# Kernel optimization log

Hardware: AMD Instinct MI355X
Metric: run time of the kernel (lower is better)

## Reference

```python
import math
import jax, jax.numpy as jnp
from jax import lax
import numpy as np

D_MODEL = 2048
BATCH = 4
SEQ = 4096
DEPTH = 4

MIX_WIDTH = D_MODEL // 2
N_BRANCH = 4
Q_BLOCK = 128
DA_QK_DIM = 64
DA_V_DIM = 2 * DA_QK_DIM
DA_HEADS = MIX_WIDTH // DA_V_DIM
HG_DK = 128
HG_DV = 128
HG_HEADS = MIX_WIDTH // HG_DK
HG_CHUNK = 64
RW_HEAD = 64
RW_HEADS = MIX_WIDTH // RW_HEAD
RW_W_RANK = 64
RW_A_RANK = 64
RW_V_RANK = 32
RW_LN_EPS = 64e-5
SB_DIM = 128
SB_HEADS = MIX_WIDTH // SB_DIM
REL_BUCKETS = 32
REL_MAX_DIST = 128
LN_EPS = 1e-5
RMS_EPS = 1e-6
DEEPNORM_ALPHA = (2 * DEPTH) ** 0.25
DEEPNORM_BETA = (8 * DEPTH) ** -0.25

RW_MIX = 3 * MIX_WIDTH + RW_W_RANK + RW_A_RANK
COL_SIZES = (
    DA_HEADS * 2 * DA_QK_DIM, DA_HEADS * 2 * DA_QK_DIM, DA_HEADS * DA_V_DIM, MIX_WIDTH,
    HG_HEADS * HG_DK, HG_HEADS * HG_DK, HG_HEADS * HG_DV, MIX_WIDTH,
    RW_MIX, MIX_WIDTH,
    SB_HEADS * SB_DIM, SB_HEADS * SB_DIM, SB_HEADS * SB_DIM, MIX_WIDTH,
    N_BRANCH * D_MODEL,
)
IN_COLS = sum(COL_SIZES)
SPLIT_POINTS = tuple(int(c) for c in np.cumsum(COL_SIZES)[:-1])
RW_SPLITS = (MIX_WIDTH, 2 * MIX_WIDTH, 3 * MIX_WIDTH, 3 * MIX_WIDTH + RW_W_RANK)
MERGE_SPLITS = tuple(D_MODEL * i for i in range(1, N_BRANCH))


def layer_norm(x, g, b, eps=LN_EPS):
    xf = x.astype(jnp.float32)
    mu = jnp.mean(xf, -1, keepdims=True)
    var = jnp.mean(jnp.square(xf - mu), -1, keepdims=True)
    return ((xf - mu) * lax.rsqrt(var + eps) * g + b).astype(x.dtype)


def rms_norm(x, g, eps=RMS_EPS):
    xf = x.astype(jnp.float32)
    return (xf * lax.rsqrt(jnp.mean(xf * xf, -1, keepdims=True) + eps) * g).astype(x.dtype)


def token_shift(z):
    return jnp.pad(z[:, :-1], ((0, 0), (1, 0), (0, 0)))


def t5_bucket(dist):
    max_exact = REL_BUCKETS // 2
    n = jnp.maximum(dist, 0)
    nf = jnp.maximum(n, 1).astype(jnp.float32)
    large = max_exact + (jnp.log(nf / max_exact) / math.log(REL_MAX_DIST / max_exact)
                         * (REL_BUCKETS - max_exact)).astype(jnp.int32)
    large = jnp.minimum(large, REL_BUCKETS - 1)
    return jnp.where(n < max_exact, n, large)


def diff_attention(q, k, v, rel_table, lam, subln_g, layer):
    B, S, H, _, Dk = q.shape
    Dv = v.shape[-1]
    lam_init = 0.8 - 0.6 * math.exp(-0.3 * layer)
    lamf = lam.astype(jnp.float32)
    lam_full = jnp.exp(jnp.sum(lamf[0] * lamf[1])) - jnp.exp(jnp.sum(lamf[2] * lamf[3])) + lam_init
    nb = S // Q_BLOCK
    qb = q.reshape(B, nb, Q_BLOCK, H, 2, Dk).transpose(1, 0, 2, 3, 4, 5)
    kpos = jnp.arange(S)
    scale = Dk ** -0.5

    def block(args):
        qi, bi = args
        qpos = bi * Q_BLOCK + jnp.arange(Q_BLOCK)
        dist = qpos[:, None] - kpos[None, :]
        bias = rel_table[t5_bucket(dist)].astype(jnp.float32).transpose(2, 0, 1)
        s = jnp.einsum('bqhmd,bkhmd->bhmqk', qi, k).astype(jnp.float32) * scale + bias[None, :, None]
        s = jnp.where((dist >= 0)[None, None, None], s, -jnp.inf)
        p = jax.nn.softmax(s, axis=-1)
        a = p[:, :, 0] - lam_full * p[:, :, 1]
        return jnp.einsum('bhqk,bkhd->bqhd', a.astype(v.dtype), v)

    o = lax.map(block, (qb, jnp.arange(nb)))
    o = o.transpose(1, 0, 2, 3, 4).reshape(B, S, H, Dv)
    o = rms_norm(o, subln_g) * (1.0 - lam_init)
    return o.reshape(B, S, H * Dv)


def hgrn2_chunked(q, log_f, k, i):
    B, S, H, Dk = q.shape
    Dv = i.shape[-1]
    nc = S // HG_CHUNK
    f32 = jnp.float32

    def to_chunks(t):
        return t.astype(f32).reshape(B, nc, HG_CHUNK, H, t.shape[-1]).transpose(1, 0, 3, 2, 4)

    causal = jnp.tril(jnp.ones((HG_CHUNK, HG_CHUNK), dtype=bool))[:, :, None]

    def step(state, xs):
        qc, lfc, kc, ic = xs
        b = jnp.cumsum(lfc, axis=2)
        inter = jnp.einsum('bhcd,bhde->bhce', qc * jnp.exp(b), state)
        diff = b[:, :, :, None, :] - b[:, :, None, :, :]
        decay = jnp.exp(jnp.where(causal, diff, -jnp.inf))
        scores = jnp.sum(qc[:, :, :, None, :] * decay * kc[:, :, None, :, :], axis=-1)
        intra = jnp.einsum('bhts,bhse->bhte', scores, ic)
        b_last = b[:, :, -1:, :]
        state = (jnp.exp(b_last[:, :, 0, :])[..., None] * state
                 + jnp.einsum('bhsd,bhse->bhde', kc * jnp.exp(b_last - b), ic))
        return state, inter + intra

    state0 = jnp.zeros((B, H, Dk, Dv), f32)
    _, o = lax.scan(step, state0, (to_chunks(q), to_chunks(log_f), to_chunks(k), to_chunks(i)))
    return o.transpose(1, 0, 3, 2, 4).reshape(B, S, H, Dv)


def rwkv7_scan(r, w, k, v, a, b):
    B, S, H, N = r.shape

    def step(state, xs):
        rt, wt, kt, vt, at, bt = xs
        sa = jnp.einsum('bhvk,bhk->bhv', state, at)
        state = state * wt[:, :, None, :] + sa[..., None] * bt[:, :, None, :] + vt[..., None] * kt[:, :, None, :]
        return state, jnp.einsum('bhvk,bhk->bhv', state, rt)

    xs = tuple(t.transpose(1, 0, 2, 3) for t in (r, w, k, v, a, b))
    _, o = lax.scan(step, jnp.zeros((B, H, N, N), jnp.float32), xs)
    return o.transpose(1, 0, 2, 3)


def rwkv7_branch(zm, zg, v_gate_logit, v_first, mu, w0, w2, a0, a2, k_k, k_a, r_k, lnx_g, lnx_b):
    B, S, _ = zm.shape
    dt = zm.dtype
    f32 = jnp.float32
    zm = (zm + (token_shift(zm) - zm) * mu).astype(f32)
    r, k, v, wd, ad = jnp.split(zm, RW_SPLITS, axis=-1)
    w_log = -jax.nn.softplus(-(w0 + jnp.tanh(wd) @ w2)) - 0.5
    decay = jnp.exp(-jnp.exp(w_log))
    a = jax.nn.sigmoid(a0 + ad @ a2)
    if v_first is None:
        v_first = v
    else:
        v = v + (v_first - v) * jax.nn.sigmoid(v_gate_logit.astype(f32))

    def hd(t):
        return t.reshape(B, S, RW_HEADS, RW_HEAD)

    kk = hd(k * k_k)
    kk = kk / jnp.maximum(jnp.sqrt(jnp.sum(kk * kk, -1, keepdims=True)), 1e-12)
    k = k * (1.0 + (a - 1.0) * k_a)
    rh, kh, vh, ah = hd(r), hd(k), hd(v), hd(a)
    o = rwkv7_scan(rh, hd(decay), kh, vh, -kk, kk * ah)
    mu_o = jnp.mean(o, -1, keepdims=True)
    var_o = jnp.mean(jnp.square(o - mu_o), -1, keepdims=True)
    g_h = lnx_g.reshape(RW_HEADS, RW_HEAD)
    b_h = lnx_b.reshape(RW_HEADS, RW_HEAD)
    o = (o - mu_o) * lax.rsqrt(var_o + RW_LN_EPS) * g_h + b_h
    o = o + jnp.sum(rh * kh * r_k, -1, keepdims=True) * vh
    y = o.reshape(B, S, MIX_WIDTH).astype(dt) * jax.nn.silu(zg)
    return y, v_first


def stick_breaking_attention(q, k, v):
    B, S, H, D = q.shape
    nb = S // Q_BLOCK
    qb = q.reshape(B, nb, Q_BLOCK, H, D).transpose(1, 0, 2, 3, 4)
    kpos = jnp.arange(S)
    scale = D ** -0.5

    def block(args):
        qi, bi = args
        qpos = bi * Q_BLOCK + jnp.arange(Q_BLOCK)
        strict = (qpos[:, None] > kpos[None, :])[None, None]
        z = jnp.einsum('bqhd,bkhd->bhqk', qi, k).astype(jnp.float32) * scale
        log_beta = jax.nn.log_sigmoid(z)
        log_keep = jnp.where(strict, jax.nn.log_sigmoid(-z), 0.0)
        between = lax.cumsum(log_keep, axis=3, reverse=True) - log_keep
        wgt = jnp.where(strict, jnp.exp(log_beta + between), 0.0)
        return jnp.einsum('bhqk,bkhd->bqhd', wgt.astype(v.dtype), v)

    o = lax.map(block, (qb, jnp.arange(nb)))
    return o.transpose(1, 0, 2, 3, 4).reshape(B, S, H * D)


def setup_inputs(seed: int = 0) -> dict:
    key = jax.random.key(seed)
    ks = jax.random.split(key, 32)
    nrm = jax.random.normal
    f32 = jnp.float32
    L1 = DEPTH - 1
    return {
        'x': nrm(ks[0], (BATCH, SEQ, D_MODEL), f32),
        'w_in': nrm(ks[1], (DEPTH, D_MODEL, IN_COLS), f32) * D_MODEL ** -0.5,
        'rel_bias': nrm(ks[2], (REL_BUCKETS, DA_HEADS), f32) * 0.5,
        'da_lambda': nrm(ks[3], (DEPTH, 4, DA_QK_DIM), f32) * 0.1,
        'da_subln': 1.0 + 0.02 * nrm(ks[4], (DEPTH, DA_V_DIM), f32),
        'hg_lower': nrm(ks[5], (DEPTH, HG_HEADS * HG_DK), f32) * 0.5,
        'hg_norm': 1.0 + 0.02 * nrm(ks[6], (DEPTH, HG_DV), f32),
        'rw_mu': jax.random.uniform(ks[7], (DEPTH, RW_MIX), f32),
        'rw_w0': jax.random.uniform(ks[8], (DEPTH, MIX_WIDTH), f32, -6.0, -1.0),
        'rw_w2': nrm(ks[9], (DEPTH, RW_W_RANK, MIX_WIDTH), f32) * 0.1 * RW_W_RANK ** -0.5,
        'rw_a0': nrm(ks[10], (DEPTH, MIX_WIDTH), f32) * 0.1,
        'rw_a2': nrm(ks[11], (DEPTH, RW_A_RANK, MIX_WIDTH), f32) * 0.5 * RW_A_RANK ** -0.5,
        'rw_v1': nrm(ks[12], (L1, D_MODEL, RW_V_RANK), f32) * D_MODEL ** -0.5,
        'rw_v_mu': jax.random.uniform(ks[13], (L1, RW_V_RANK), f32),
        'rw_v0': 1.0 + 0.1 * nrm(ks[14], (L1, MIX_WIDTH), f32),
        'rw_v2': nrm(ks[15], (L1, RW_V_RANK, MIX_WIDTH), f32) * 0.5 * RW_V_RANK ** -0.5,
        'rw_kk': 0.85 + 0.05 * nrm(ks[16], (DEPTH, MIX_WIDTH), f32),
        'rw_ka': 1.0 + 0.05 * nrm(ks[17], (DEPTH, MIX_WIDTH), f32),
        'rw_rk': nrm(ks[18], (DEPTH, RW_HEADS, RW_HEAD), f32) * 0.1,
        'rw_lnx_g': 1.0 + 0.02 * nrm(ks[19], (DEPTH, MIX_WIDTH), f32),
        'rw_lnx_b': 0.02 * nrm(ks[20], (DEPTH, MIX_WIDTH), f32),
        'w_branch': nrm(ks[21], (DEPTH, N_BRANCH, MIX_WIDTH, D_MODEL), f32) * MIX_WIDTH ** -0.5,
        'w_out': nrm(ks[22], (DEPTH, D_MODEL, D_MODEL), f32) * D_MODEL ** -0.5 * DEEPNORM_BETA,
        'ln_g': 1.0 + 0.02 * nrm(ks[23], (DEPTH, D_MODEL), f32),
        'ln_b': 0.02 * nrm(ks[24], (DEPTH, D_MODEL), f32),
    }


def reference(x, w_in, rel_bias, da_lambda, da_subln, hg_lower, hg_norm, rw_mu, rw_w0, rw_w2, rw_a0,
              rw_a2, rw_v1, rw_v_mu, rw_v0, rw_v2, rw_kk, rw_ka, rw_rk, rw_lnx_g, rw_lnx_b,
              w_branch, w_out, ln_g, ln_b):
    B, S, _ = x.shape
    f32 = jnp.float32
    lbs = jnp.cumsum(jax.nn.softmax(hg_lower.astype(f32), axis=0), axis=0)
    lbs = lbs - lbs[0:1]
    h = x
    v_first = None
    for l in range(DEPTH):
        z = h @ w_in[l]
        (a_q, a_k, a_v, a_g, h_q, h_f, h_i, h_g, r_mix, r_g,
         s_q, s_k, s_v, s_g, m_g) = jnp.split(z, SPLIT_POINTS, axis=-1)

        y_a = diff_attention(a_q.reshape(B, S, DA_HEADS, 2, DA_QK_DIM), a_k.reshape(B, S, DA_HEADS, 2, DA_QK_DIM),
                             a_v.reshape(B, S, DA_HEADS, DA_V_DIM), rel_bias, da_lambda[l], da_subln[l], l)
        y_a = y_a * jax.nn.silu(a_g)

        lb = lbs[l]
        zf = h_f.astype(f32)
# ... rest of the reference not shown
```

## Files before the change

kernel.hip:

```cpp
#ifdef EMU
#include "emu.h"
#else
#include <hip/hip_runtime.h>
#include <cstdio>
#include <cstdint>
#endif

#ifndef CFG_D_MODEL
#define CFG_D_MODEL 2048
#endif
#ifndef CFG_BATCH
#define CFG_BATCH 4
#endif
#ifndef CFG_SEQ
#define CFG_SEQ 4096
#endif
#ifndef CFG_DEPTH
#define CFG_DEPTH 4
#endif
constexpr int D = CFG_D_MODEL, NB = CFG_BATCH, S = CFG_SEQ, L = CFG_DEPTH, MIX = D / 2, M = NB * S;
constexpr int AH = MIX / 128, HH = MIX / 128, RH = MIX / 64, SH = MIX / 128;
constexpr int RW_MIX = 3 * MIX + 128;
constexpr int C_AQ = 0, C_AK = MIX, C_AV = 2 * MIX, C_AG = 3 * MIX, C_HQ = 4 * MIX, C_HF = 5 * MIX, C_HI = 6 * MIX, C_HG = 7 * MIX;
constexpr int C_RM = 8 * MIX, C_RG = C_RM + RW_MIX, C_SQ = C_RG + MIX, C_SK = C_SQ + MIX, C_SV = C_SK + MIX, C_SG = C_SV + MIX, C_MG = C_SG + MIX;
// ... 86 lines not shown
DI unsigned f2u(float f) { return __builtin_bit_cast(unsigned, f); }
#endif
#ifdef EMU
#define SCHED_FENCE()
#else
#define SCHED_FENCE() __builtin_amdgcn_sched_barrier(0)
#endif
typedef LAS char* lptr;
#ifdef EMU
DI int TID() { return (int)threadIdx.x; }
#else
DI int TID() { int t = (int)threadIdx.x; asm volatile("" : "+v"(t)); return t; }
#endif
DI float bf2f(bf16_t v) { return u2f(((unsigned)v) << 16); }
DI bf16_t f2bf(float f) { unsigned u = f2u(f); return (bf16_t)((u + 0x7fffu + ((u >> 16) & 1u)) >> 16); }
DI unsigned pk2(float lo, float hi) { return (unsigned)f2bf(lo) | ((unsigned)f2bf(hi) << 16); }
DI float bflo(unsigned w) { return u2f(w << 16); }
DI float bfhi(unsigned w) { return u2f(w & 0xffff0000u); }
DI float fexp(float x) { return ex2(x * LOG2E); }
DI float flog(float x) { return lg2(x) * LN2; }
DI float fsigmoid(float x) { return frcp(1.f + fexp(-x)); }
DI float fsilu(float x) { return x * fsigmoid(x); }
DI float fsoftplus(float x) { return fmaxf(x, 0.f) + flog(1.f + fexp(-fabsf(x))); }
DI int crow(int i, int h) { return (i & 3) + 8 * (i >> 2) + 4 * h; }
DI bf16x8 pack8(float a0, float a1, float a2, float a3, float a4, float a5, float a6, float a7) {
    u32x4 w; w.x = pk2(a0, a1); w.y = pk2(a2, a3); w.z = pk2(a4, a5); w.w = pk2(a6, a7); return __builtin_bit_cast(bf16x8, w);
}
DI bf16x8 cat4(s16x4 lo, s16x4 hi) { return __builtin_shufflevector(lo, hi, 0, 1, 2, 3, 4, 5, 6, 7); }

struct Params {
    const float* in[25];
// ... 304 lines not shown
      for (size_t i = gt; i < (size_t)L * MIX * 32; i += NGT) { const int j = (int)(i % 32); const int c = (int)((i / 32) % MIX); const int l = (int)(i / ((size_t)32 * MIX));
          V2T[i] = (l > 0) ? f2bf(p->in[I_V2][((size_t)(l - 1) * 32 + j) * MIX + c]) : (bf16_t)0; } }
    if (blockIdx.x == 0) {
        float* LAM = (float*)(p->ws + SM_LAM); float* LB = (float*)(p->ws + SM_LB); float* BT = (float*)(p->ws + SM_BT);
        if (tid < L) { const float* lm = p->in[I_LAM] + (size_t)tid * 256; float s1 = 0.f, s2 = 0.f;
            for (int i = 0; i < 64; ++i) { s1 += lm[i] * lm[64 + i]; s2 += lm[128 + i] * lm[192 + i]; }
            const float li = 0.8f - 0.6f * expf(-0.3f * (float)tid); LAM[tid] = expf(s1) - expf(s2) + li; LAM[L + tid] = li; }
        for (int c = tid; c < MIX; c += 512) { float mx = -1e30f; for (int l = 0; l < L; ++l) mx = fmaxf(mx, p->in[I_HGLOW][(size_t)l * MIX + c]);
            float den = 0.f; for (int l = 0; l < L; ++l) den += expf(p->in[I_HGLOW][(size_t)l * MIX + c] - mx);
            float cum = 0.f; for (int l = 0; l < L; ++l) { if (l > 0) cum += expf(p->in[I_HGLOW][(size_t)l * MIX + c] - mx) / den;
                LB[(size_t)l * MIX + c] = cum; LB[(size_t)(L + l) * MIX + c] = (l > 0) ? logf(cum) : -1e30f; LB[(size_t)(2 * L + l) * MIX + c] = log1pf(-cum); } }
        for (int i = tid; i < AH * 132; i += 512) { const int h = i / 132, d = i % 132; const int bk = (d >= 128) ? 31 : t5_bucket(d); BT[i] = p->in[I_REL][bk * AH + h] * LOG2E; }
    }
}
constexpr int ATT_KSTR = 272, ATT_VSTR = 320;
constexpr int ATT_K_OFF = 0, ATT_V_OFF = 64 * ATT_KSTR, ATT_BT_OFF = ATT_V_OFF + 64 * ATT_VSTR, ATT_X_OFF = 40960;
struct KVRegs { u32x4 k[2], v[2]; };
DI void load_kv(KVRegs& rg, const bf16_t* Z, size_t row0, int kcol, int vcol, int tid) {
#pragma unroll
    for (int i = 0; i < 2; ++i) { const int pc = tid + 512 * i, row = pc >> 4, c16 = pc & 15;
        rg.k[i] = *(const u32x4*)(Z + (row0 + row) * ZLD + kcol + c16 * 8);
        rg.v[i] = *(const u32x4*)(Z + (row0 + row) * ZLD + vcol + c16 * 8); }
}
DI void store_kv(const KVRegs& rg, lptr lds, int tid) {
#pragma unroll
    for (int i = 0; i < 2; ++i) { const int pc = tid + 512 * i, row = pc >> 4, c16 = pc & 15;
        *(LAS u32x4*)(lds + ATT_K_OFF + row * ATT_KSTR + c16 * 16) = rg.k[i];
        *(LAS u32x4*)(lds + ATT_V_OFF + row * ATT_VSTR + c16 * 16) = rg.v[i]; }
}
DI void pv_acc(f32x16 (&o)[4], const f32x16& pt, lptr lds, int kh, int lane) {
    const int hh = lane >> 5, gsub = (lane >> 4) & 1, i16 = lane & 15, qq = i16 >> 2, pp = i16 & 3;
#pragma unroll
    for (int s = 0; s < 2; ++s) {
        const bf16x8 pb = pack8(pt[8 * s], pt[8 * s + 1], pt[8 * s + 2], pt[8 * s + 3], pt[8 * s + 4], pt[8 * s + 5], pt[8 * s + 6], pt[8 * s + 7]);
        const lptr vrow = lds + ATT_V_OFF + (32 * kh + 16 * s + 4 * hh + qq) * ATT_VSTR + gsub * 32 + pp * 8;
#pragma unroll
        for (int db = 0; db < 4; ++db) {
            const s16x4 lo = TR_READ(vrow + db * 64), hi = TR_READ(vrow + 8 * ATT_VSTR + db * 64);
            o[db] = MFMA32(cat4(lo, hi), pb, o[db]); }
    }
}
DI void phase_att_a(KP p, int layer, lptr lds, int unit) {
    const int tid = TID(), lane = tid & 63, wid = RFL(tid >> 6), r = lane & 31, hh = lane >> 5;
    constexpr int NQB = S / 128;
    const int qb = NQB - 1 - (unit % NQB), bh = unit / NQB, h = bh % AH, b = bh / AH;
    const int mp = wid & 1, qs = wid >> 1, q0 = qb * 128, qw0 = q0 + 32 * qs, q = qw0 + r;
    const bf16_t* Z = (const bf16_t*)(p->ws + WS_Z); const size_t rowb = (size_t)b * S;
    const float* LAM = (const float*)(p->ws + SM_LAM); const float lam_full = LAM[layer], lam_init = LAM[L + layer];
    LAS float* BT = (LAS float*)(lds + ATT_BT_OFF);
    __syncthreads();
    if (tid < 132) BT[tid] = ((const float*)(p->ws + SM_BT))[h * 132 + tid];
    bf16x8 qf[4];
    { const bf16_t* qp = Z + (rowb + q) * ZLD + C_AQ + h * 128 + mp * 64 + 8 * hh; const float qsc = 0.125f * LOG2E;
#pragma unroll
      for (int ds = 0; ds < 4; ++ds) { const u32x4 w = *(const u32x4*)(qp + 16 * ds);
          qf[ds] = pack8(bflo(w.x) * qsc, bfhi(w.x) * qsc, bflo(w.y) * qsc, bfhi(w.y) * qsc, bflo(w.z) * qsc, bfhi(w.z) * qsc, bflo(w.w) * qsc, bfhi(w.w) * qsc); } }
    f32x16 o[4];
#pragma unroll
    for (int db = 0; db < 4; ++db)
#pragma unroll
        for (int i = 0; i < 16; ++i) o[db][i] = 0.f;
    float mrun = -INFINITY, lrun = 0.f;
    const int nkt = (q0 + 128) / 64;
    KVRegs rg; load_kv(rg, Z, rowb, C_AK + h * 128, C_AV + h * 128, tid);
    for (int kt = 0; kt < nkt; ++kt) {
        const int k0 = kt * 64;
        __syncthreads();
        store_kv(rg, lds, tid);
        if (kt + 1 < nkt) load_kv(rg, Z, rowb + k0 + 64, C_AK + h * 128, C_AV + h * 128, tid);
        __syncthreads();
        if (k0 <= qw0 + 31) {
#pragma unroll 1
            for (int kh = 0; kh < 2; ++kh) {
                if (k0 + 32 * kh > qw0 + 31) break;
                f32x16 sc;
#pragma unroll
                for (int i = 0; i < 16; ++i) sc[i] = 0.f;
#pragma unroll
                for (int ds = 0; ds < 4; ++ds) { const bf16x8 a = *(const LAS bf16x8*)(lds + ATT_K_OFF + (32 * kh + r) * ATT_KSTR + mp * 128 + ds * 32 + hh * 16); sc = MFMA32(a, qf[ds], sc); }
                const int kbase = k0 + 32 * kh;
                if (qw0 - (kbase + 31) >= 128) { const float cb = BT[128];
#pragma unroll
                    for (int i = 0; i < 16; ++i) sc[i] += cb;
                } else {
#pragma unroll
                    for (int i = 0; i < 16; ++i) { const int dist = q - (kbase + crow(i, hh)); const int di = dist < 0 ? 0 : (dist > 128 ? 128 : dist);
                        sc[i] = (dist < 0) ? -INFINITY : sc[i] + BT[di]; }
                }
                float mx = sc[0];
#pragma unroll
                for (int i = 1; i < 16; ++i) mx = fmaxf(mx, sc[i]);
                mx = fmaxf(mx, __shfl_xor(mx, 32));
                const float mnew = fmaxf(mrun, mx), alpha = ex2(mrun - mnew);
                float sum = 0.f;
#pragma unroll
                for (int i = 0; i < 16; ++i) { const float e = ex2(sc[i] - mnew); sc[i] = e; sum += e; }
                sum += __shfl_xor(sum, 32);
                lrun = lrun * alpha + sum; mrun = mnew;
                if (ANY(alpha != 1.f)) {
#pragma unroll
                    for (int db = 0; db < 4; ++db)
#pragma unroll
                        for (int i = 0; i < 16; ++i) o[db][i] *= alpha; }
                pv_acc(o, sc, lds, kh, lane);
            }
        }
    }
    __syncthreads();
    const float inv = 1.f / lrun;
    LAS float* X = (LAS float*)(lds + ATT_X_OFF) + (qs * 32 + r) * 132;
    if (mp == 1) {
#pragma unroll
        for (int db = 0; db < 4; ++db)
#pragma unroll
            for (int g = 0; g < 4; ++g) { f32x4 v; v[0] = o[db][4 * g] * inv * lam_full; v[1] = o[db][4 * g + 1] * inv * lam_full; v[2] = o[db][4 * g + 2] * inv * lam_full; v[3] = o[db][4 * g + 3] * inv * lam_full;
                *(LAS f32x4*)(X + 32 * db + 8 * g + 4 * hh) = v; }
    }
    __syncthreads();
    if (mp == 0) {
        float ss = 0.f;
#pragma unroll
// ... 8 lines not shown
        const bf16_t* gp = Z + (rowb + q) * ZLD + C_AG + h * 128; bf16_t* yp = (bf16_t*)(p->ws + WS_Y) + (rowb + q) * (4 * MIX) + 0 * MIX + h * 128;
#pragma unroll
        for (int db = 0; db < 4; ++db)
#pragma unroll
            for (int g = 0; g < 4; ++g) { const int d = 32 * db + 8 * g + 4 * hh; const u32x2 gw = *(const u32x2*)(gp + d); const f32x4 sv = *(const f32x4*)(sg + d);
                u32x2 w; w.x = pk2(o[db][4 * g] * rinv * sv[0] * fsilu(bflo(gw.x)), o[db][4 * g + 1] * rinv * sv[1] * fsilu(bfhi(gw.x)));
                w.y = pk2(o[db][4 * g + 2] * rinv * sv[2] * fsilu(bflo(gw.y)), o[db][4 * g + 3] * rinv * sv[3] * fsilu(bfhi(gw.y)));
                *(u32x2*)(yp + d) = w; }
    }
}

constexpr float SB_CUT = -110.f;
DI void phase_att_d(KP p, int layer, lptr lds, int unit) {
    const int tid = TID(), lane = tid & 63, wid = RFL(tid >> 6), r = lane & 31, hh = lane >> 5;
    constexpr int NQB = S / 256;
    const int qb = NQB - 1 - (unit % NQB), bh = unit / NQB, h = bh % SH, b = bh / SH;
    const int q0 = qb * 256, qw0 = q0 + 32 * wid, q = qw0 + r;
    const bf16_t* Z = (const bf16_t*)(p->ws + WS_Z); const size_t rowb = (size_t)b * S;
    LAS int* FLG = (LAS int*)(lds + ATT_BT_OFF);
    bf16x8 qf[8];
    { const bf16_t* qp = Z + (rowb + q) * ZLD + C_SQ + h * 128 + 8 * hh; const float qsc = 0.08838834764831845f;
#pragma unroll
      for (int ds = 0; ds < 8; ++ds) { const u32x4 w = *(const u32x4*)(qp + 16 * ds);
          qf[ds] = pack8(bflo(w.x) * qsc, bfhi(w.x) * qsc, bflo(w.y) * qsc, bfhi(w.y) * qsc, bflo(w.z) * qsc, bfhi(w.z) * qsc, bflo(w.w) * qsc, bfhi(w.w) * qsc); } }
    f32x16 o[4];
#pragma unroll
    for (int db = 0; db < 4; ++db)
#pragma unroll
        for (int i = 0; i < 16; ++i) o[db][i] = 0.f;
    float carry = 0.f;
    KVRegs rg; load_kv(rg, Z, rowb + (size_t)((q0 + 255) / 64) * 64, C_SK + h * 128, C_SV + h * 128, tid);
    for (int kt = (q0 + 255) / 64; kt >= 0; --kt) {
        const int k0 = kt * 64;
        __syncthreads();
        store_kv(rg, lds, tid);
        if (kt > 0) load_kv(rg, Z, rowb + k0 - 64, C_SK + h * 128, C_SV + h * 128, tid);
        __syncthreads();
        if (k0 < qw0 + 31) {
#pragma unroll 1
            for (int kh = 1; kh >= 0; --kh) {
                if (k0 + 32 * kh >= qw0 + 31) continue;
                f32x16 z;
#pragma unroll
                for (int i = 0; i < 16; ++i) z[i] = 0.f;
#pragma unroll
                for (int ds = 0; ds < 8; ++ds) { const bf16x8 a = *(const LAS bf16x8*)(lds + ATT_K_OFF + (32 * kh + r) * ATT_KSTR + ds * 32 + hh * 16); z = MFMA32(a, qf[ds], z); }
                f32x16 lk; float gsum[4];
#pragma unroll
                for (int g = 0; g < 4; ++g) { gsum[g] = 0.f;
#pragma unroll
                    for (int e = 0; e < 4; ++e) { const int i = 4 * g + e; const bool valid = (k0 + 32 * kh + crow(i, hh)) < q; const float sp = fsoftplus(z[i]);
                        lk[i] = valid ? -sp : 0.f; z[i] = valid ? (z[i] - sp) : -INFINITY; gsum[g] += lk[i]; } }
                float og[4];
#pragma unroll
                for (int g = 0; g < 4; ++g) og[g] = __shfl_xor(gsum[g], 32);
                float suf[4]; float run = 0.f;
#pragma unroll
                for (int g = 3; g >= 0; --g) {
                    if (hh == 1) { suf[g] = run; run += gsum[g] + og[g]; }
                    else { suf[g] = run + og[g]; run += gsum[g] + og[g]; }
                }
#pragma unroll
                for (int g = 0; g < 4; ++g) { float inner = 0.f;
#pragma unroll
                    for (int e = 3; e >= 0; --e) { const int i = 4 * g + e; const float between = carry + suf[g] + inner; inner += lk[i]; z[i] = ex2((z[i] + between) * LOG2E); } }
                carry += run;
                pv_acc(o, z, lds, kh, lane);
            }
        }
        const int active = ANY(carry > SB_CUT) ? 1 : 0;
        if (lane == 0) FLG[wid] = active;
        __syncthreads();
        int anyact = 0;
#pragma unroll
        for (int w = 0; w < 8; ++w) anyact |= FLG[w];
        if (!anyact) break;
    }
    const bf16_t* gp = Z + (rowb + q) * ZLD + C_SG + h * 128; bf16_t* yp = (bf16_t*)(p->ws + WS_Y) + (rowb + q) * (4 * MIX) + 3 * MIX + h * 128;
#pragma unroll
    for (int db = 0; db < 4; ++db)
#pragma unroll
        for (int g = 0; g < 4; ++g) { const int d = 32 * db + 8 * g + 4 * hh; const u32x2 gw = *(const u32x2*)(gp + d);
            u32x2 w; w.x = pk2(o[db][4 * g] * fsilu(bflo(gw.x)), o[db][4 * g + 1] * fsilu(bfhi(gw.x)));
            w.y = pk2(o[db][4 * g + 2] * fsilu(bflo(gw.y)), o[db][4 * g + 3] * fsilu(bfhi(gw.y)));
            *(u32x2*)(yp + d) = w; }
}
constexpr int HG_STR = 144;
constexpr int HG_QT = 0, HG_KT = 128 * HG_STR, HG_IT = 2 * 128 * HG_STR, HG_SC = 3 * 128 * HG_STR, HG_VEC = HG_SC + 64 * HG_STR;
DI bf16x8 hg_trfrag(lptr img, int col0, int dbase, int lane) {
    const int g = lane >> 4, i16 = lane & 15, qq = i16 >> 2, pp = i16 & 3;
// ... 396 lines not shown
}
DI float wave_sum64(float v) {
#pragma unroll
    for (int o = 1; o < 64; o <<= 1) v += __shfl_xor(v, o);
    return v; }
DI void fx_rwkv(KP p, int layer, int item, int lane) {
    const int hd = item % RH, b = item / RH, ch = hd * 64 + lane;
    const float* ZF = (const float*)(p->ws + WS_ZF) + (size_t)b * FX_T * ZLD;
    const float* mu = p->in[I_MU] + (size_t)layer * RW_MIX;
    const float mur = mu[ch], muk = mu[MIX + ch], muv = mu[2 * MIX + ch], muw = mu[3 * MIX + lane], mua = mu[3 * MIX + 64 + lane];
    const float muvd = (layer > 0 && lane < 32) ? p->in[I_VMU][(size_t)(layer - 1) * 32 + lane] : 0.f;
    const float* w2 = p->in[I_W2] + (size_t)layer * 64 * MIX + ch; const float* a2 = p->in[I_A2] + (size_t)layer * 64 * MIX + ch;
    const float* v2 = p->in[I_V2] + (size_t)(layer > 0 ? layer - 1 : 0) * 32 * MIX + ch;
    const float w0 = p->in[I_W0][(size_t)layer * MIX + ch], a0 = p->in[I_A0][(size_t)layer * MIX + ch], kq = p->in[I_KK][(size_t)layer * MIX + ch], ka = p->in[I_KA][(size_t)layer * MIX + ch], rk = p->in[I_RK][(size_t)layer * MIX + ch];
    const float v0 = p->in[I_V0][(size_t)(layer > 0 ? layer - 1 : 0) * MIX + ch];
    float pr = 0.f, pk = 0.f, pv = 0.f, pw = 0.f, pa = 0.f, pvd = 0.f;
    float xs[2 * FX_T - 1], ys[2 * FX_T - 1];
#pragma unroll
    for (int t = 0; t < FX_T; ++t) { const float* z = ZF + (size_t)t * ZLD;
        const float cr = z[C_RM + ch], ck = z[C_RM + MIX + ch], cv = z[C_RM + 2 * MIX + ch], cw = z[C_RM + 3 * MIX + lane], ca = z[C_RM + 3 * MIX + 64 + lane], cvd = (layer > 0 && lane < 32) ? z[C_VD + lane] : 0.f;
        const float r = cr + (pr - cr) * mur, k = ck + (pk - ck) * muk; float v = cv + (pv - cv) * muv;
        const float tw = tanhf(cw + (pw - cw) * muw), ad = ca + (pa - ca) * mua, vd = cvd + (pvd - cvd) * muvd;
        pr = cr; pk = ck; pv = cv; pw = cw; pa = ca; pvd = cvd;
        float lw = 0.f, la = 0.f, lv = 0.f;
        for (int j = 0; j < 64; ++j) { lw += __shfl(tw, j) * w2[(size_t)j * MIX]; la += __shfl(ad, j) * a2[(size_t)j * MIX]; }
        if (layer > 0) for (int j = 0; j < 32; ++j) lv += __shfl(vd, j) * v2[(size_t)j * MIX];
        const float wlog = -(fmaxf(-(w0 + lw), 0.f) + log1pf(expf(-fabsf(w0 + lw)))) - 0.5f, decay = expf(-expf(wlog));
        const float a = 1.f / (1.f + expf(-(a0 + la)));
        const size_t m = (size_t)b * S + t; float* VF = (float*)(p->ws + WS_VF) + m * MIX;
        if (layer == 0) VF[ch] = v; else { const float vf = VF[ch]; v = v + (vf - v) / (1.f + expf(-(v0 + lv))); }
        float kk = k * kq; const float nrm = sqrtf(wave_sum64(kk * kk)); kk = kk / fmaxf(nrm, 1e-12f);
        const float k2 = k * (1.f + (a - 1.f) * ka);
        const float bon = wave_sum64(r * k2 * rk);
        float* SCI = (float*)(p->ws + WS_SCI) + (((size_t)b * RH + hd) * S + t) * 384;
        SCI[lane] = r; SCI[64 + lane] = decay; SCI[128 + lane] = k2; SCI[192 + lane] = v; SCI[256 + lane] = -kk; SCI[320 + lane] = kk * a;
        if (lane == 0) ((float*)(p->ws + WS_BON))[m * RH + hd] = bon;
        { const float an = -kk, bn = kk * a; float sa = 0.f, ov = 0.f;
          const int nt = (t == 0) ? 0 : 2 * t - 1;
#pragma unroll
          for (int i = 0; i < 2 * FX_T - 1; ++i) if (i < nt) { sa += xs[i] * wave_sum64(ys[i] * an); ys[i] *= decay; ov += xs[i] * wave_sum64(ys[i] * r); }
          if (t > 0) { ov += sa * wave_sum64(bn * r); }
// ... 104 lines not shown
    return *slot;
}

#ifndef DBG_PHMASK
#define DBG_PHMASK 0xffff
#endif
struct BranchOrder {
    pg8::StaticOrder so;
    DM bool next(int i, pg8::Unit& u) const { if (!so.next(i, u)) return false; u.ka = (u.pn / (D / 256)) * MIX; return true; }
    DM void a_ready(const pg8::Unit&) const {}
    DM void done(const pg8::Unit&) const {}
};
#ifndef PROBE_REP
#define PROBE_REP 0
#endif
#ifndef PROBE_MIXREP
#define PROBE_MIXREP 15
#endif
#ifndef DBG_MIXMASK
#define DBG_MIXMASK 15
#endif
DI void run_phase(KP p, int rep, int l, int ph, lptr lds) {
    unsigned char* ws = p->ws;
    if (!((DBG_PHMASK >> ph) & 1)) return;
    if (ph == PH_INPROJ) {
        pg8::Gemm g{(const bf16_t*)(ws + WS_XN), (const bf16_t*)(ws + WS_WIN) + (size_t)l * NP * D, M, NP, D, D, D};
        EpiInproj E{(bf16_t*)(ws + WS_Z), ZLD, (bf16_t*)(ws + WS_RHO), CG0 / 256};
#ifndef EMU
        pg8::StaticOrder so; so.init(M, NP, gridDim.x, blockIdx.x);
        pg8::gemm_phase<EpiInproj, pg8::StaticOrder, true, true, D, D, D>((LAS unsigned char*)lds, g, so, E);
#endif
        for (int s = blockIdx.x; s < FX_NSTRIP; s += gridDim.x) phase_fx_project(p, l, lds, s);
    } else if (ph == PH_RWPREP) {
        phase_rw_prep(p, l);
        phase_fx_fix(p, l);
        for (int u = blockIdx.x; u < U_HGC; u += gridDim.x) phase_hg_local(p, l, lds, u);
    } else if (ph == PH_RWLOC) {
        phase_rw_local(p, lds);
    } else if (ph == PH_MIX) {
        unsigned* head = (unsigned*)(ws + WS_CTL) + CW_WQ + 64 * l + (rep ? 32 * 64 : 0);
        for (;;) { int u = next_unit(head, lds); if (u >= U_MIX) break;
            const int mm = rep ? PROBE_MIXREP : DBG_MIXMASK;
            if (u < U_SCAN) { if (mm & 1) phase_rw_scan(p, lds, u); continue; } u -= U_SCAN;
            if (u < U_HG) { if (mm & 2) phase_hg_scan(p, u); continue; } u -= U_HG;
            if (u < U_AA) { if (mm & 4) phase_att_a(p, l, lds, u); continue; } u -= U_AA;
            if (mm & 8) phase_att_d(p, l, lds, u); }
    } else if (ph == PH_RWPOST) {
        phase_rw_post(p, l);
        for (int u = blockIdx.x; u < U_HGC; u += gridDim.x) phase_hg_out(p, l, lds, u);
    } else if (ph == PH_BRANCH) {
        pg8::Gemm g{(const bf16_t*)(ws + WS_Y), (const bf16_t*)(ws + WS_WBR) + (size_t)l * 4 * D * MIX, M, 4 * D, MIX, 4 * MIX, MIX};
// ... 27 lines not shown
    lptr lds = (lptr)lds_raw;
    volatile LAS unsigned* MISC = (volatile LAS unsigned*)(lds + MISC_OFF);
    for (int u = threadIdx.x; u < (LDS_BYTES - LDS_RING) / 4; u += NWAVES * 64) ((LAS unsigned*)(lds + LDS_RING))[u] = 0u;
    __syncthreads();
    typedef const __attribute__((address_space(4))) Args* KA;
    KA ka = (KA)__builtin_amdgcn_kernarg_segment_ptr();
    const int mega = ka->mega, do_pro = ka->do_pro, l_lo = ka->l_lo, l_hi = ka->l_hi, ph_lo = ka->ph_lo, ph_hi = ka->ph_hi;
    auto kp = [&]() -> KP { KA k2 = ka; asm volatile("" : "+s"(k2)); return &k2->p; };
    XcdBarrier bar; bar.bar = (unsigned*)(ka->p.ws + WS_CTL) + CW_BAR; bar.x = 0; bar.st = nullptr;
    if (mega) bar = xcd_barrier_post((unsigned*)(ka->p.ws + WS_CTL) + CW_BAR, MISC + 8);
#define SEAM() do { if (mega) xcd_barrier(bar); } while (0)
    if (do_pro != 0 && ((DBG_PHMASK >> 8) & 1) != 0) { phase_prologue(kp(), lds); SEAM(); }
    for (int l = l_lo; l < l_hi; ++l) {
        if (ph_lo <= PH_INPROJ && PH_INPROJ < ph_hi) { run_phase(kp(), 0, l, PH_INPROJ, lds); SEAM(); if ((PROBE_REP >> PH_INPROJ) & 1) { run_phase(kp(), 1, l, PH_INPROJ, lds); SEAM(); } }
        if (ph_lo <= PH_RWPREP && PH_RWPREP < ph_hi) { run_phase(kp(), 0, l, PH_RWPREP, lds); SEAM(); if ((PROBE_REP >> PH_RWPREP) & 1) { run_phase(kp(), 1, l, PH_RWPREP, lds); SEAM(); } }
        if (ph_lo <= PH_RWLOC && PH_RWLOC < ph_hi) { run_phase(kp(), 0, l, PH_RWLOC, lds); SEAM(); }
        if (ph_lo <= PH_MIX && PH_MIX < ph_hi) { run_phase(kp(), 0, l, PH_MIX, lds); SEAM(); if ((PROBE_REP >> PH_MIX) & 1) { run_phase(kp(), 1, l, PH_MIX, lds); SEAM(); } }
        if (ph_lo <= PH_RWPOST && PH_RWPOST < ph_hi) { run_phase(kp(), 0, l, PH_RWPOST, lds); SEAM(); if ((PROBE_REP >> PH_RWPOST) & 1) { run_phase(kp(), 1, l, PH_RWPOST, lds); SEAM(); } }
        if (ph_lo <= PH_BRANCH && PH_BRANCH < ph_hi) { run_phase(kp(), 0, l, PH_BRANCH, lds); SEAM(); if ((PROBE_REP >> PH_BRANCH) & 1) { run_phase(kp(), 1, l, PH_BRANCH, lds); SEAM(); } }
        if (ph_lo <= PH_SUM && PH_SUM < ph_hi) { run_phase(kp(), 0, l, PH_SUM, lds); SEAM(); }
        if (ph_lo <= PH_OUT && PH_OUT < ph_hi) { run_phase(kp(), 0, l, PH_OUT, lds); SEAM(); if ((PROBE_REP >> PH_OUT) & 1) { run_phase(kp(), 1, l, PH_OUT, lds); SEAM(); } }
        if (ph_lo <= PH_LN && PH_LN < ph_hi) { run_phase(kp(), 0, l, PH_LN, lds); SEAM(); }
    }
#undef SEAM
}

#ifndef MK_MEGA
#define MK_MEGA 1
#endif
extern "C" void kernel_launch(void* const* d_in, const int* in_sizes, int n_in, void* d_out, int out_size, void* d_ws, size_t ws_size, hipStream_t stream) {
    static int grid = 0;
    if (grid == 0) {
        if (n_in != 25 || in_sizes[0] != M * D || out_size != M * D || ws_size < WS_END) { fprintf(stderr, "kernel_launch: shape/workspace mismatch (n_in %d, in0 %d, out %d, ws %zu need %zu)\n", n_in, n_in > 0 ? in_sizes[0] : -1, out_size, ws_size, (size_t)WS_END); grid = -1; return; }
        int dev = 0, cus = 0, per_cu = 0;
        if (hipGetDevice(&dev) != hipSuccess || hipDeviceGetAttribute(&cus, hipDeviceAttributeMultiprocessorCount, dev) != hipSuccess) { grid = -1; return; }
// ... 23 lines not shown
```

Before: 15.03 ms.

## Double-buffer attention K/V tiles, reorder units, hardware bf16 pack, batch RWKV LoRA

The differential and stick-breaking attention phases now ping-pong two LDS K/V buffers, so each tile iteration needs one barrier instead of two and the next tile's global load overlaps compute. Differential attention also scores both 32-key halves in one pass with a shared max and rescale. Work units are reordered so query blocks are outermost across batch and head, and float-to-bf16 packing uses the hardware convert. The RWKV fix-up batches its LoRA shuffle-dot loops across timesteps, and new probe knobs add optional phase repeats and selection. The costs are more LDS and register pressure, and a small risk of rounding differences from the hardware conversion.

```diff
diff --git a/kernel.hip b/kernel.hip
--- a/kernel.hip
+++ b/kernel.hip
@@ -124,7 +124,12 @@
 #endif
 DI float bf2f(bf16_t v) { return u2f(((unsigned)v) << 16); }
 DI bf16_t f2bf(float f) { unsigned u = f2u(f); return (bf16_t)((u + 0x7fffu + ((u >> 16) & 1u)) >> 16); }
+#ifdef EMU
 DI unsigned pk2(float lo, float hi) { return (unsigned)f2bf(lo) | ((unsigned)f2bf(hi) << 16); }
+#else
+typedef __bf16 bf16x2_hw __attribute__((ext_vector_type(2)));
+DI unsigned pk2(float lo, float hi) { const f32x2 v = {lo, hi}; return __builtin_bit_cast(unsigned, __builtin_convertvector(v, bf16x2_hw)); }
+#endif
 DI float bflo(unsigned w) { return u2f(w << 16); }
 DI float bfhi(unsigned w) { return u2f(w & 0xffff0000u); }
 DI float fexp(float x) { return ex2(x * LOG2E); }
@@ -459,7 +464,7 @@
     }
 }
 constexpr int ATT_KSTR = 272, ATT_VSTR = 320;
-constexpr int ATT_K_OFF = 0, ATT_V_OFF = 64 * ATT_KSTR, ATT_BT_OFF = ATT_V_OFF + 64 * ATT_VSTR, ATT_X_OFF = 40960;
+constexpr int ATT_K_OFF = 0, ATT_V_OFF = 64 * ATT_KSTR, ATT_BUF = ATT_V_OFF + 64 * ATT_VSTR, ATT_BT_OFF = 2 * ATT_BUF, ATT_X_OFF = 0;
 struct KVRegs { u32x4 k[2], v[2]; };
 DI void load_kv(KVRegs& rg, const bf16_t* Z, size_t row0, int kcol, int vcol, int tid) {
 #pragma unroll
@@ -488,7 +493,7 @@
 DI void phase_att_a(KP p, int layer, lptr lds, int unit) {
     const int tid = TID(), lane = tid & 63, wid = RFL(tid >> 6), r = lane & 31, hh = lane >> 5;
     constexpr int NQB = S / 128;
-    const int qb = NQB - 1 - (unit % NQB), bh = unit / NQB, h = bh % AH, b = bh / AH;
+    const int qb = NQB - 1 - (unit / (NB * AH)), bh = unit % (NB * AH), h = bh % AH, b = bh / AH;
     const int mp = wid & 1, qs = wid >> 1, q0 = qb * 128, qw0 = q0 + 32 * qs, q = qw0 + r;
     const bf16_t* Z = (const bf16_t*)(p->ws + WS_Z); const size_t rowb = (size_t)b * S;
     const float* LAM = (const float*)(p->ws + SM_LAM); const float lam_full = LAM[layer], lam_init = LAM[L + layer];
@@ -508,48 +513,46 @@
     float mrun = -INFINITY, lrun = 0.f;
     const int nkt = (q0 + 128) / 64;
     KVRegs rg; load_kv(rg, Z, rowb, C_AK + h * 128, C_AV + h * 128, tid);
+    store_kv(rg, lds, tid);
+    if (nkt > 1) load_kv(rg, Z, rowb + 64, C_AK + h * 128, C_AV + h * 128, tid);
+    __syncthreads();
     for (int kt = 0; kt < nkt; ++kt) {
-        const int k0 = kt * 64;
+        const int k0 = kt * 64; const lptr buf = lds + (kt & 1) * ATT_BUF;
+        if (kt + 1 < nkt) store_kv(rg, lds + ((kt + 1) & 1) * ATT_BUF, tid);
+        if (kt + 2 < nkt) load_kv(rg, Z, rowb + k0 + 128, C_AK + h * 128, C_AV + h * 128, tid);
+        if (k0 <= qw0 + 31) {
+            const bool two = (k0 + 32 <= qw0 + 31);
+            const bool far = (qw0 - (k0 + 63) >= 128);
+            const float cinit = far ? BT[128] : 0.f;
+            f32x16 sc0, sc1;
+#pragma unroll
+            for (int i = 0; i < 16; ++i) { sc0[i] = cinit; sc1[i] = cinit; }
+#pragma unroll
+            for (int ds = 0; ds < 4; ++ds) { sc0 = MFMA32(*(const LAS bf16x8*)(buf + ATT_K_OFF + r * ATT_KSTR + mp * 128 + ds * 32 + hh * 16), qf[ds], sc0);
+                if (two) sc1 = MFMA32(*(const LAS bf16x8*)(buf + ATT_K_OFF + (32 + r) * ATT_KSTR + mp * 128 + ds * 32 + hh * 16), qf[ds], sc1); }
+            if (!far) {
+#pragma unroll
+                for (int i = 0; i < 16; ++i) { const int d0 = q - (k0 + crow(i, hh)), d1 = d0 - 32; const int i0 = d0 < 0 ? 0 : (d0 > 128 ? 128 : d0), i1 = d1 < 0 ? 0 : (d1 > 128 ? 128 : d1);
+                    sc0[i] = (d0 < 0) ? -INFINITY : sc0[i] + BT[i0]; sc1[i] = (d1 < 0 || !two) ? -INFINITY : sc1[i] + BT[i1]; }
+            }
+            float mx = fmaxf(sc0[0], sc1[0]);
+#pragma unroll
+            for (int i = 1; i < 16; ++i) mx = fmaxf(mx, fmaxf(sc0[i], sc1[i]));
+            mx = fmaxf(mx, __shfl_xor(mx, 32));
+            const float mnew = fmaxf(mrun, mx), alpha = ex2(mrun - mnew);
+            float sum = 0.f;
+#pragma unroll
+            for (int i = 0; i < 16; ++i) { const float e0 = ex2(sc0[i] - mnew), e1 = ex2(sc1[i] - mnew); sc0[i] = e0; sc1[i] = e1; sum += e0 + e1; }
+            sum += __shfl_xor(sum, 32);
+            lrun = lrun * alpha + sum; mrun = mnew;
+            if (ANY(alpha != 1.f)) {
+#pragma unroll
+                for (int db = 0; db < 4; ++db)
+#pragma unroll
+                    for (int i = 0; i < 16; ++i) o[db][i] *= alpha; }
+            pv_acc(o, sc0, buf, 0, lane); if (two) pv_acc(o, sc1, buf, 1, lane);
+        }
         __syncthreads();
-        store_kv(rg, lds, tid);
-        if (kt + 1 < nkt) load_kv(rg, Z, rowb + k0 + 64, C_AK + h * 128, C_AV + h * 128, tid);
-        __syncthreads();
-        if (k0 <= qw0 + 31) {
-#pragma unroll 1
-            for (int kh = 0; kh < 2; ++kh) {
-                if (k0 + 32 * kh > qw0 + 31) break;
-                f32x16 sc;
-#pragma unroll
-                for (int i = 0; i < 16; ++i) sc[i] = 0.f;
-#pragma unroll
-                for (int ds = 0; ds < 4; ++ds) { const bf16x8 a = *(const LAS bf16x8*)(lds + ATT_K_OFF + (32 * kh + r) * ATT_KSTR + mp * 128 + ds * 32 + hh * 16); sc = MFMA32(a, qf[ds], sc); }
-                const int kbase = k0 + 32 * kh;
-                if (qw0 - (kbase + 31) >= 128) { const float cb = BT[128];
-#pragma unroll
-                    for (int i = 0; i < 16; ++i) sc[i] += cb;
-                } else {
-#pragma unroll
-                    for (int i = 0; i < 16; ++i) { const int dist = q - (kbase + crow(i, hh)); const int di = dist < 0 ? 0 : (dist > 128 ? 128 : dist);
-                        sc[i] = (dist < 0) ? -INFINITY : sc[i] + BT[di]; }
-                }
-                float mx = sc[0];
-#pragma unroll
-                for (int i = 1; i < 16; ++i) mx = fmaxf(mx, sc[i]);
-                mx = fmaxf(mx, __shfl_xor(mx, 32));
-                const float mnew = fmaxf(mrun, mx), alpha = ex2(mrun - mnew);
-                float sum = 0.f;
-#pragma unroll
-                for (int i = 0; i < 16; ++i) { const float e = ex2(sc[i] - mnew); sc[i] = e; sum += e; }
-                sum += __shfl_xor(sum, 32);
-                lrun = lrun * alpha + sum; mrun = mnew;
-                if (ANY(alpha != 1.f)) {
-#pragma unroll
-                    for (int db = 0; db < 4; ++db)
-#pragma unroll
-                        for (int i = 0; i < 16; ++i) o[db][i] *= alpha; }
-                pv_acc(o, sc, lds, kh, lane);
-            }
-        }
     }
     __syncthreads();
     const float inv = 1.f / lrun;
@@ -588,7 +591,7 @@
 DI void phase_att_d(KP p, int layer, lptr lds, int unit) {
     const int tid = TID(), lane = tid & 63, wid = RFL(tid >> 6), r = lane & 31, hh = lane >> 5;
     constexpr int NQB = S / 256;
-    const int qb = NQB - 1 - (unit % NQB), bh = unit / NQB, h = bh % SH, b = bh / SH;
+    const int qb = NQB - 1 - (unit / (NB * SH)), bh = unit % (NB * SH), h = bh % SH, b = bh / SH;
     const int q0 = qb * 256, qw0 = q0 + 32 * wid, q = qw0 + r;
     const bf16_t* Z = (const bf16_t*)(p->ws + WS_Z); const size_t rowb = (size_t)b * S;
     LAS int* FLG = (LAS int*)(lds + ATT_BT_OFF);
@@ -603,13 +606,16 @@
 #pragma unroll
         for (int i = 0; i < 16; ++i) o[db][i] = 0.f;
     float carry = 0.f;
-    KVRegs rg; load_kv(rg, Z, rowb + (size_t)((q0 + 255) / 64) * 64, C_SK + h * 128, C_SV + h * 128, tid);
-    for (int kt = (q0 + 255) / 64; kt >= 0; --kt) {
-        const int k0 = kt * 64;
-        __syncthreads();
-        store_kv(rg, lds, tid);
-        if (kt > 0) load_kv(rg, Z, rowb + k0 - 64, C_SK + h * 128, C_SV + h * 128, tid);
-        __syncthreads();
+    const int kt_hi = (q0 + 255) / 64;
+    __syncthreads();
+    KVRegs rg; load_kv(rg, Z, rowb + (size_t)kt_hi * 64, C_SK + h * 128, C_SV + h * 128, tid);
+    store_kv(rg, lds + (kt_hi & 1) * ATT_BUF, tid);
+    if (kt_hi > 0) load_kv(rg, Z, rowb + (size_t)(kt_hi - 1) * 64, C_SK + h * 128, C_SV + h * 128, tid);
+    __syncthreads();
+    for (int kt = kt_hi; kt >= 0; --kt) {
+        const int k0 = kt * 64; const lptr buf = lds + (kt & 1) * ATT_BUF;
+        if (kt > 0) store_kv(rg, lds + ((kt - 1) & 1) * ATT_BUF, tid);
+        if (kt > 1) load_kv(rg, Z, rowb + k0 - 128, C_SK + h * 128, C_SV + h * 128, tid);
         if (k0 < qw0 + 31) {
 #pragma unroll 1
             for (int kh = 1; kh >= 0; --kh) {
@@ -618,7 +624,7 @@
 #pragma unroll
                 for (int i = 0; i < 16; ++i) z[i] = 0.f;
 #pragma unroll
-                for (int ds = 0; ds < 8; ++ds) { const bf16x8 a = *(const LAS bf16x8*)(lds + ATT_K_OFF + (32 * kh + r) * ATT_KSTR + ds * 32 + hh * 16); z = MFMA32(a, qf[ds], z); }
+                for (int ds = 0; ds < 8; ++ds) { const bf16x8 a = *(const LAS bf16x8*)(buf + ATT_K_OFF + (32 * kh + r) * ATT_KSTR + ds * 32 + hh * 16); z = MFMA32(a, qf[ds], z); }
                 f32x16 lk; float gsum[4];
 #pragma unroll
                 for (int g = 0; g < 4; ++g) { gsum[g] = 0.f;
@@ -639,15 +645,15 @@
 #pragma unroll
                     for (int e = 3; e >= 0; --e) { const int i = 4 * g + e; const float between = carry + suf[g] + inner; inner += lk[i]; z[i] = ex2((z[i] + between) * LOG2E); } }
                 carry += run;
-                pv_acc(o, z, lds, kh, lane);
+                pv_acc(o, z, buf, kh, lane);
             }
         }
         const int active = ANY(carry > SB_CUT) ? 1 : 0;
-        if (lane == 0) FLG[wid] = active;
+        if (lane == 0) FLG[(kt & 1) * 8 + wid] = active;
         __syncthreads();
         int anyact = 0;
 #pragma unroll
-        for (int w = 0; w < 8; ++w) anyact |= FLG[w];
+        for (int w = 0; w < 8; ++w) anyact |= FLG[(kt & 1) * 8 + w];
         if (!anyact) break;
     }
     const bf16_t* gp = Z + (rowb + q) * ZLD + C_SG + h * 128; bf16_t* yp = (bf16_t*)(p->ws + WS_Y) + (rowb + q) * (4 * MIX) + 3 * MIX + h * 128;
@@ -1074,17 +1080,29 @@
     const float* v2 = p->in[I_V2] + (size_t)(layer > 0 ? layer - 1 : 0) * 32 * MIX + ch;
     const float w0 = p->in[I_W0][(size_t)layer * MIX + ch], a0 = p->in[I_A0][(size_t)layer * MIX + ch], kq = p->in[I_KK][(size_t)layer * MIX + ch], ka = p->in[I_KA][(size_t)layer * MIX + ch], rk = p->in[I_RK][(size_t)layer * MIX + ch];
     const float v0 = p->in[I_V0][(size_t)(layer > 0 ? layer - 1 : 0) * MIX + ch];
-    float pr = 0.f, pk = 0.f, pv = 0.f, pw = 0.f, pa = 0.f, pvd = 0.f;
+    float rv[FX_T], kv[FX_T], vv[FX_T], tw[FX_T], ad[FX_T], vd[FX_T];
+    { float pr = 0.f, pk = 0.f, pv = 0.f, pw = 0.f, pa = 0.f, pvd = 0.f;
+#pragma unroll
+      for (int t = 0; t < FX_T; ++t) { const float* z = ZF + (size_t)t * ZLD;
+          const float cr = z[C_RM + ch], ck = z[C_RM + MIX + ch], cv = z[C_RM + 2 * MIX + ch], cw = z[C_RM + 3 * MIX + lane], ca = z[C_RM + 3 * MIX + 64 + lane], cvd = (layer > 0 && lane < 32) ? z[C_VD + lane] : 0.f;
+          rv[t] = cr + (pr - cr) * mur; kv[t] = ck + (pk - ck) * muk; vv[t] = cv + (pv - cv) * muv;
+          tw[t] = tanhf(cw + (pw - cw) * muw); ad[t] = ca + (pa - ca) * mua; vd[t] = cvd + (pvd - cvd) * muvd;
+          pr = cr; pk = ck; pv = cv; pw = cw; pa = ca; pvd = cvd; } }
+    float lwv[FX_T], lav[FX_T], lvv[FX_T];
+#pragma unroll
+    for (int t = 0; t < FX_T; ++t) { lwv[t] = 0.f; lav[t] = 0.f; lvv[t] = 0.f; }
+#pragma unroll 8
+    for (int j = 0; j < 64; ++j) { const float w2j = w2[(size_t)j * MIX], a2j = a2[(size_t)j * MIX];
+#pragma unroll
+        for (int t = 0; t < FX_T; ++t) { lwv[t] += __shfl(tw[t], j) * w2j; lav[t] += __shfl(ad[t], j) * a2j; } }
+    if (layer > 0) {
+#pragma unroll 8
+        for (int j = 0; j < 32; ++j) { const float v2j = v2[(size_t)j * MIX];
+#pragma unroll
+            for (int t = 0; t < FX_T; ++t) lvv[t] += __shfl(vd[t], j) * v2j; } }
     float xs[2 * FX_T - 1], ys[2 * FX_T - 1];
 #pragma unroll
-    for (int t = 0; t < FX_T; ++t) { const float* z = ZF + (size_t)t * ZLD;
-        const float cr = z[C_RM + ch], ck = z[C_RM + MIX + ch], cv = z[C_RM + 2 * MIX + ch], cw = z[C_RM + 3 * MIX + lane], ca = z[C_RM + 3 * MIX + 64 + lane], cvd = (layer > 0 && lane < 32) ? z[C_VD + lane] : 0.f;
-        const float r = cr + (pr - cr) * mur, k = ck + (pk - ck) * muk; float v = cv + (pv - cv) * muv;
-        const float tw = tanhf(cw + (pw - cw) * muw), ad = ca + (pa - ca) * mua, vd = cvd + (pvd - cvd) * muvd;
-        pr = cr; pk = ck; pv = cv; pw = cw; pa = ca; pvd = cvd;
-        float lw = 0.f, la = 0.f, lv = 0.f;
-        for (int j = 0; j < 64; ++j) { lw += __shfl(tw, j) * w2[(size_t)j * MIX]; la += __shfl(ad, j) * a2[(size_t)j * MIX]; }
-        if (layer > 0) for (int j = 0; j < 32; ++j) lv += __shfl(vd, j) * v2[(size_t)j * MIX];
+    for (int t = 0; t < FX_T; ++t) { const float r = rv[t], k = kv[t], lw = lwv[t], la = lav[t], lv = lvv[t]; float v = vv[t];
         const float wlog = -(fmaxf(-(w0 + lw), 0.f) + log1pf(expf(-fabsf(w0 + lw)))) - 0.5f, decay = expf(-expf(wlog));
         const float a = 1.f / (1.f + expf(-(a0 + la)));
         const size_t m = (size_t)b * S + t; float* VF = (float*)(p->ws + WS_VF) + m * MIX;
@@ -1219,6 +1237,9 @@
 #ifndef PROBE_REP
 #define PROBE_REP 0
 #endif
+#ifndef PROBE_PREPSEL
+#define PROBE_PREPSEL 7
+#endif
 #ifndef PROBE_MIXREP
 #define PROBE_MIXREP 15
 #endif
@@ -1237,9 +1258,10 @@
 #endif
         for (int s = blockIdx.x; s < FX_NSTRIP; s += gridDim.x) phase_fx_project(p, l, lds, s);
     } else if (ph == PH_RWPREP) {
-        phase_rw_prep(p, l);
-        phase_fx_fix(p, l);
-        for (int u = blockIdx.x; u < U_HGC; u += gridDim.x) phase_hg_local(p, l, lds, u);
+        const int psel = rep ? PROBE_PREPSEL : 7;
+        if (psel & 1) phase_rw_prep(p, l);
+        if (psel & 2) phase_fx_fix(p, l);
+        if (psel & 4) for (int u = blockIdx.x; u < U_HGC; u += gridDim.x) phase_hg_local(p, l, lds, u);
     } else if (ph == PH_RWLOC) {
         phase_rw_local(p, lds);
     } else if (ph == PH_MIX) {
@@ -1297,11 +1319,11 @@
     for (int l = l_lo; l < l_hi; ++l) {
         if (ph_lo <= PH_INPROJ && PH_INPROJ < ph_hi) { run_phase(kp(), 0, l, PH_INPROJ, lds); SEAM(); if ((PROBE_REP >> PH_INPROJ) & 1) { run_phase(kp(), 1, l, PH_INPROJ, lds); SEAM(); } }
         if (ph_lo <= PH_RWPREP && PH_RWPREP < ph_hi) { run_phase(kp(), 0, l, PH_RWPREP, lds); SEAM(); if ((PROBE_REP >> PH_RWPREP) & 1) { run_phase(kp(), 1, l, PH_RWPREP, lds); SEAM(); } }
-        if (ph_lo <= PH_RWLOC && PH_RWLOC < ph_hi) { run_phase(kp(), 0, l, PH_RWLOC, lds); SEAM(); }
+        if (ph_lo <= PH_RWLOC && PH_RWLOC < ph_hi) { run_phase(kp(), 0, l, PH_RWLOC, lds); SEAM(); if ((PROBE_REP >> PH_RWLOC) & 1) { run_phase(kp(), 1, l, PH_RWLOC, lds); SEAM(); } }
         if (ph_lo <= PH_MIX && PH_MIX < ph_hi) { run_phase(kp(), 0, l, PH_MIX, lds); SEAM(); if ((PROBE_REP >> PH_MIX) & 1) { run_phase(kp(), 1, l, PH_MIX, lds); SEAM(); } }
         if (ph_lo <= PH_RWPOST && PH_RWPOST < ph_hi) { run_phase(kp(), 0, l, PH_RWPOST, lds); SEAM(); if ((PROBE_REP >> PH_RWPOST) & 1) { run_phase(kp(), 1, l, PH_RWPOST, lds); SEAM(); } }
         if (ph_lo <= PH_BRANCH && PH_BRANCH < ph_hi) { run_phase(kp(), 0, l, PH_BRANCH, lds); SEAM(); if ((PROBE_REP >> PH_BRANCH) & 1) { run_phase(kp(), 1, l, PH_BRANCH, lds); SEAM(); } }
-        if (ph_lo <= PH_SUM && PH_SUM < ph_hi) { run_phase(kp(), 0, l, PH_SUM, lds); SEAM(); }
+        if (ph_lo <= PH_SUM && PH_SUM < ph_hi) { run_phase(kp(), 0, l, PH_SUM, lds); SEAM(); if ((PROBE_REP >> PH_SUM) & 1) { run_phase(kp(), 1, l, PH_SUM, lds); SEAM(); } }
         if (ph_lo <= PH_OUT && PH_OUT < ph_hi) { run_phase(kp(), 0, l, PH_OUT, lds); SEAM(); if ((PROBE_REP >> PH_OUT) & 1) { run_phase(kp(), 1, l, PH_OUT, lds); SEAM(); } }
         if (ph_lo <= PH_LN && PH_LN < ph_hi) { run_phase(kp(), 0, l, PH_LN, lds); SEAM(); }
     }
```

Result: no change. 14.82 ms (-1.4%).
